# Performance work log

Measured on AMD Instinct MI355X. Metric: run time of the kernel, lower is better.

Reference implementation:

```python
"""Hybrid parallel-branch decoder block (Griffin-style gated merge) with two causal token mixers.

Inputs:
  x          (BATCH, SEQ, D_MODEL)  residual stream
  norm_g     (DEPTH, D_MODEL)       pre-RMSNorm gains
  w_in       (DEPTH, D_MODEL, IN_WIDTH) single combined input projection
  qnorm_a/knorm_a, qnorm_b/knorm_b (DEPTH, HEAD_DIM) QK-norm gains
  sinks_a    (DEPTH, A_Q_HEADS)     learned attention-sink logits of mixer A
  rel_bias   (N_BUCKETS, A_Q_HEADS + B_HEADS) T5 relative-position bias, shared by all layers
  w_proj_a   (DEPTH, A_WIDTH, D_MODEL), w_proj_b (DEPTH, B_WIDTH, D_MODEL) branch projections
  w_out      (DEPTH, D_MODEL, D_MODEL) output projection
Output: (BATCH, SEQ, D_MODEL)

Per layer: h = RMSNorm(x); one projection h @ w_in is split into
  mixer A: sliding-window (128) GQA with per-head sinks, banded 128-blocks, + SiLU gate path
  mixer B: DSA-style indexer top-k sparse attention (gathered keys), + SiLU gate path
  per-channel sigmoid merge gates (one per branch)
  y = x + W_out( g_A * P_A(attnA * silu(zA)) + g_B * P_B(attnB * silu(zB)) )
"""
import math
import jax, jax.numpy as jnp
from jax import lax
import numpy as np

D_MODEL = 1024
BATCH = 8
SEQ = 2048
DEPTH = 1

HEAD_DIM = 64
A_Q_HEADS = 8
A_KV_HEADS = 2
A_GROUPS = A_Q_HEADS // A_KV_HEADS
A_WIDTH = A_Q_HEADS * HEAD_DIM
B_HEADS = 8
B_WIDTH = B_HEADS * HEAD_DIM
IDX_HEADS = 8
IDX_DIM = 32
WINDOW = 128
BLOCK = 128
TOPK_MAX = 256
N_BUCKETS = 32
MAX_DISTANCE = 128
RMS_EPS = 1e-6
SPLIT_SIZES = (
    A_WIDTH,
    A_KV_HEADS * HEAD_DIM,
    A_KV_HEADS * HEAD_DIM,
    A_WIDTH,
    B_WIDTH,
    B_WIDTH,
    B_WIDTH,
    B_WIDTH,
    IDX_HEADS * IDX_DIM,
    IDX_DIM,
    IDX_HEADS,
    2 * D_MODEL,
)
IN_WIDTH = sum(SPLIT_SIZES)


def rms_norm(x, g):
    xf = x.astype(jnp.float32)
    xf = xf * lax.rsqrt(jnp.mean(xf * xf, axis=-1, keepdims=True) + RMS_EPS)
    return (xf * g.astype(jnp.float32)).astype(x.dtype)


def t5_bucket(n):
    """Causal T5 bucket of distance n = t - s (>= 0): 16 exact, 16 log-spaced up to MAX_DISTANCE."""
    n = jnp.maximum(n, 0)
    max_exact = N_BUCKETS // 2
    nf = jnp.maximum(n, 1).astype(jnp.float32)
    large = max_exact + (jnp.log(nf / max_exact) / math.log(MAX_DISTANCE / max_exact)
                         * (N_BUCKETS - max_exact)).astype(jnp.int32)
    large = jnp.minimum(large, N_BUCKETS - 1)
    return jnp.where(n < max_exact, n, large)


def swa_sink_attention(q, k, v, sinks, table_a):
    """q (B,S,HQ,D); k,v (B,S,HKV,D); sinks (HQ,); table_a (N_BUCKETS,HQ) -> (B,S,HQ*D)."""
    B, S = q.shape[0], q.shape[1]
    nb = S // BLOCK
    qb = q.reshape(B, nb, BLOCK, A_KV_HEADS, A_GROUPS, HEAD_DIM)

    def band(t):
        tp = jnp.pad(t, ((0, 0), (BLOCK, 0), (0, 0), (0, 0)))
        prev = tp[:, :S].reshape(B, nb, BLOCK, A_KV_HEADS, HEAD_DIM)
        cur = t.reshape(B, nb, BLOCK, A_KV_HEADS, HEAD_DIM)
        return jnp.concatenate([prev, cur], axis=2)

    kb, vb = band(k), band(v)
    scores = jnp.einsum('bnqhgd,bnkhd->bnhgqk', qb, kb,
                        preferred_element_type=jnp.float32) * (HEAD_DIM ** -0.5)
    t_loc = jnp.arange(BLOCK)[:, None]
    s_loc = jnp.arange(2 * BLOCK)[None, :]
    dist = t_loc + BLOCK - s_loc
    bias = table_a.astype(jnp.float32)[t5_bucket(dist)]
    bias = bias.transpose(2, 0, 1).reshape(A_KV_HEADS, A_GROUPS, BLOCK, 2 * BLOCK)
    blk = jnp.arange(nb)[:, None, None]
    valid = (dist >= 0) & (dist < WINDOW) & (blk * BLOCK - BLOCK + s_loc >= 0)
    scores = jnp.where(valid[None, :, None, None], scores + bias, -jnp.inf)
    sink = jnp.broadcast_to(
        sinks.astype(jnp.float32).reshape(A_KV_HEADS, A_GROUPS)[None, None, :, :, None, None],
        scores.shape[:-1] + (1,))
    probs = jax.nn.softmax(jnp.concatenate([scores, sink], axis=-1), axis=-1)[..., :-1]
    out = jnp.einsum('bnhgqk,bnkhd->bnqhgd', probs.astype(v.dtype), vb)
    return out.reshape(B, S, A_Q_HEADS * HEAD_DIM)


def dsa_attention(q, k, v, q_idx, k_idx, w_idx, table_b):
    """q,k,v (B,S,H,D); q_idx (B,S,HI,DI); k_idx (B,S,DI); w_idx (B,S,HI) -> (B,S,H*D)."""
    B, S = q.shape[0], q.shape[1]
    nb = S // BLOCK
    top_k = min(TOPK_MAX, S // 4)
    k_flat = k.reshape(B, S, B_HEADS * HEAD_DIM)
    v_flat = v.reshape(B, S, B_HEADS * HEAD_DIM)
    key_pos = jnp.arange(S)
    gather = jax.vmap(lambda table, ix: table[ix])

    def one_block(args):
        i, qblk, qiblk, wblk = args
        t = i * BLOCK + jnp.arange(BLOCK)
        dots = jnp.einsum('bqhe,bse->bqhs', qiblk, k_idx,
                          preferred_element_type=jnp.float32) * (IDX_DIM ** -0.5)
        w = wblk.astype(jnp.float32) * (IDX_HEADS ** -0.5)
        score_idx = jnp.einsum('bqh,bqhs->bqs', w, jax.nn.relu(dots))
        causal = key_pos[None, :] <= t[:, None]
        score_idx = jnp.where(causal[None], score_idx, -jnp.inf)
        _, idx = lax.top_k(score_idx, top_k)
        valid = idx <= t[None, :, None]
        kg = gather(k_flat, idx).reshape(B, BLOCK, top_k, B_HEADS, HEAD_DIM)
        vg = gather(v_flat, idx).reshape(B, BLOCK, top_k, B_HEADS, HEAD_DIM)
        sc = jnp.einsum('bqhd,bqkhd->bhqk', qblk, kg,
                        preferred_element_type=jnp.float32) * (HEAD_DIM ** -0.5)
        bias = table_b.astype(jnp.float32)[t5_bucket(t[None, :, None] - idx)]
        sc = jnp.where(valid[:, None], sc + bias.transpose(0, 3, 1, 2), -jnp.inf)
        p = jax.nn.softmax(sc, axis=-1)
        return jnp.einsum('bhqk,bqkhd->bqhd', p.astype(v.dtype), vg)

    def to_blocks(t):
        return jnp.moveaxis(t.reshape((B, nb, BLOCK) + t.shape[2:]), 1, 0)

    outs = lax.map(one_block, (jnp.arange(nb), to_blocks(q), to_blocks(q_idx), to_blocks(w_idx)))
    return jnp.moveaxis(outs, 0, 1).reshape(B, S, B_HEADS * HEAD_DIM)


def setup_inputs(seed: int = 0) -> dict:
    key = jax.random.key(seed)
    ks = jax.random.split(key, 12)
    f32 = jnp.float32
    return {
        "x": jax.random.normal(ks[0], (BATCH, SEQ, D_MODEL), f32),
        "norm_g": 1.0 + 0.05 * jax.random.normal(ks[1], (DEPTH, D_MODEL), f32),
        "w_in": jax.random.normal(ks[2], (DEPTH, D_MODEL, IN_WIDTH), f32) * D_MODEL ** -0.5,
        "qnorm_a": 1.0 + 0.05 * jax.random.normal(ks[3], (DEPTH, HEAD_DIM), f32),
        "knorm_a": 1.0 + 0.05 * jax.random.normal(ks[4], (DEPTH, HEAD_DIM), f32),
        "sinks_a": 0.5 * jax.random.normal(ks[5], (DEPTH, A_Q_HEADS), f32),
        "qnorm_b": 1.0 + 0.05 * jax.random.normal(ks[6], (DEPTH, HEAD_DIM), f32),
        "knorm_b": 1.0 + 0.05 * jax.random.normal(ks[7], (DEPTH, HEAD_DIM), f32),
        "rel_bias": 0.5 * jax.random.normal(ks[8], (N_BUCKETS, A_Q_HEADS + B_HEADS), f32),
        "w_proj_a": jax.random.normal(ks[9], (DEPTH, A_WIDTH, D_MODEL), f32) * A_WIDTH ** -0.5,
        "w_proj_b": jax.random.normal(ks[10], (DEPTH, B_WIDTH, D_MODEL), f32) * B_WIDTH ** -0.5,
        "w_out": jax.random.normal(ks[11], (DEPTH, D_MODEL, D_MODEL), f32) * D_MODEL ** -0.5,
    }


def reference(x, norm_g, w_in, qnorm_a, knorm_a, sinks_a, qnorm_b, knorm_b, rel_bias,
              w_proj_a, w_proj_b, w_out):
    B, S = x.shape[0], x.shape[1]
    offsets = [int(o) for o in np.cumsum(SPLIT_SIZES)[:-1]]
    table_a = rel_bias[:, :A_Q_HEADS]
    table_b = rel_bias[:, A_Q_HEADS:]
    for l in range(DEPTH):
        h = rms_norm(x, norm_g[l])
        proj = jnp.einsum('bsd,de->bse', h, w_in[l])
        (qa, ka, va, za, qb, kb, vb, zb, qi, ki, wi, gates) = jnp.split(proj, offsets, axis=-1)
        qa = rms_norm(qa.reshape(B, S, A_Q_HEADS, HEAD_DIM), qnorm_a[l])
        ka = rms_norm(ka.reshape(B, S, A_KV_HEADS, HEAD_DIM), knorm_a[l])
        va = va.reshape(B, S, A_KV_HEADS, HEAD_DIM)
        ya = swa_sink_attention(qa, ka, va, sinks_a[l], table_a) * jax.nn.silu(za)
        qb = rms_norm(qb.reshape(B, S, B_HEADS, HEAD_DIM), qnorm_b[l])
        kb = rms_norm(kb.reshape(B, S, B_HEADS, HEAD_DIM), knorm_b[l])
        vb = vb.reshape(B, S, B_HEADS, HEAD_DIM)
        qi = qi.reshape(B, S, IDX_HEADS, IDX_DIM)
        yb = dsa_attention(qb, kb, vb, qi, ki, wi, table_b) * jax.nn.silu(zb)
        g = jax.nn.sigmoid(gates.astype(jnp.float32)).astype(x.dtype)
        merged = (g[..., :D_MODEL] * jnp.einsum('bse,ed->bsd', ya, w_proj_a[l])
                  + g[..., D_MODEL:] * jnp.einsum('bse,ed->bsd', yb, w_proj_b[l]))
        x = x + jnp.einsum('bsd,de->bse', merged, w_out[l])
    return x
```

## Files before the change

### kernel.hip

```cpp
#include <hip/hip_runtime.h>
#include <hip/hip_cooperative_groups.h>
#include <cstdio>
#include <cstdint>
namespace cg = cooperative_groups;

#define LAS __attribute__((address_space(3)))
typedef _Float16 h16;
typedef _Float16 h16x2 __attribute__((ext_vector_type(2)));
typedef _Float16 h16x4 __attribute__((ext_vector_type(4)));
typedef _Float16 h16x8 __attribute__((ext_vector_type(8)));
typedef float f32x2 __attribute__((ext_vector_type(2)));
typedef float f32x4 __attribute__((ext_vector_type(4)));
typedef float f32x16 __attribute__((ext_vector_type(16)));
typedef unsigned u32x2 __attribute__((ext_vector_type(2)));
typedef unsigned u32x4 __attribute__((ext_vector_type(4)));
typedef short s16x4 __attribute__((ext_vector_type(4)));

__device__ __forceinline__ unsigned pkh(float lo, float hi) { const f32x2 v = {lo, hi}; const h16x2 h = __builtin_convertvector(v, h16x2); return __builtin_bit_cast(unsigned, h); }
__device__ __forceinline__ float sigmoidf_fast(float g) { g = fminf(fmaxf(g, -30.f), 30.f); return __builtin_amdgcn_rcpf(1.0f + __builtin_amdgcn_exp2f(-1.4426950408889634f * g)); }

constexpr int NBATCH = 8, SEQ = 2048, DM = 1024, MROWS = NBATCH * SEQ, INW = 5672;
constexpr int IDXP = 304;
constexpr float RMS_EPS = 1e-6f, LOG2E = 1.4426950408889634f, QSCALE = 0.125f * 1.4426950408889634f;
constexpr float HSCALE = 16.f, WSCALE = 64.f, INV_HW = 1.0f / (16.f * 64.f);
constexpr size_t MiB = 1u << 20;
constexpr size_t WS_H2 = 0;
constexpr size_t WS_Y = 0, WS_MG = 32 * MiB;
constexpr size_t WS_WIN = 64 * MiB;
constexpr size_t WS_WP = 77 * MiB, WS_WO = 79 * MiB;
constexpr size_t WS_QA = 81 * MiB, WS_KVA = 97 * MiB, WS_ZA = 105 * MiB, WS_QB = 121 * MiB, WS_KB = 137 * MiB, WS_VB = 153 * MiB, WS_ZB = 169 * MiB;
constexpr size_t WS_IDX = 185 * MiB, IDX_BYTES = (size_t)MROWS * IDXP * 4;
constexpr size_t WS_MASK = 242 * MiB;
constexpr size_t WS_CTL = 246 * MiB, CTL_BYTES = 16384;
constexpr size_t WS_END = 247 * MiB;
static_assert(WS_IDX + 3 * IDX_BYTES <= WS_MASK, "ws map");

namespace pg8 {
#define PG8_LAS __attribute__((address_space(3)))
constexpr int BM = 256, BK = 64, HALF = 128, HTB = HALF * BK * 2  , STAGE_BYTES = 8 * HTB, NXCD = 8, WGM = 8;

__host__ __device__ __forceinline__ int lds_byte(int r, int c) { const int st = (r >> 4) * 2 + (c >> 5), rr = r & 15, cc = c & 31, ob = rr * 64 + cc * 2; return st * 1024 + (ob ^ (((ob >> 9) & 1) << 5)); }
__host__ __device__ __forceinline__ void stage_rc(int b, int& R, int& C) { const int st = b / 1024, sb = b % 1024, swz = sb ^ (((sb >> 9) & 1) << 5); R = (st >> 1) * 16 + swz / 64; C = (st & 1) * 32 + (swz % 64) / 2; }
__host__ __device__ __forceinline__ int perm32(int rho) { const int n = rho >> 4, i = rho & 15; return 8 * (i >> 2) + 4 * n + (i & 3); }

struct Unit { int pm, pn; };

struct StaticOrder {
    int nM, nN, nwg, G, c;
    __host__ __device__ void init(int M, int N, int G_, int c_) { nM = M / BM; nN = N / BM; nwg = nM * nN; G = G_; c = c_; }
    __host__ __device__ bool next(int i, Unit& u) const {
        const long L = (long)i * G + c; if (L >= nwg) return false;
        int wgid = (int)L; { const int q = nwg / NXCD, r = nwg % NXCD, xcd = wgid % NXCD, off = wgid / NXCD; wgid = (xcd < r ? xcd * (q + 1) : r * (q + 1) + (xcd - r) * q) + off; }
        const int nig = WGM * nN, gid = wgid / nig, fm = gid * WGM, gsz = (nM - fm) < WGM ? (nM - fm) : WGM;
        u.pm = fm + ((wgid % nig) % gsz); u.pn = (wgid % nig) / gsz; return true;
    }
    __device__ __forceinline__ void a_ready(const Unit&) const {}
    __device__ __forceinline__ void done(const Unit&) const {}
};

struct GemmPlain { const h16* A; const h16* Bt; int lda, K;
    __device__ __forceinline__ const char* aptr(const Unit& u) const { return (const char*)(A + (size_t)u.pm * BM * lda); }
    __device__ __forceinline__ const char* bptr(const Unit& u) const { return (const char*)(Bt + (size_t)u.pn * BM * K); } };
struct GemmIn { const h16* H2; const h16* Wt; int lda, K;
    __device__ __forceinline__ const char* aptr(const Unit& u) const { return (const char*)(H2 + (size_t)u.pm * BM * lda + ((u.pn == 23 || u.pn == 24) ? 0 : 1024)); }
    __device__ __forceinline__ const char* bptr(const Unit& u) const { const int bt = u.pn < 23 ? u.pn : u.pn - 2; return (const char*)(Wt + (size_t)bt * BM * K); } };

struct EpiIn {
    static constexpr bool PERM = true, AFTER_DRAIN = false, MID = false;
    unsigned char* ws; h16* G;
    __device__ __forceinline__ void operator()(const f32x4 (&acc)[2][2][4][2], const Unit& u, int wr, int wc, int fr, int fq) const {
        const int pn = u.pn, row0 = u.pm * BM + wr * 64 + fr, cl = wc * 32 + 8 * fq;
        if (pn < 21) {
            h16* base; int ldc, colt;
            if (pn < 2)       { base = (h16*)(ws + WS_QA);  ldc = 512; colt = pn * 256; }
            else if (pn == 2) { base = (h16*)(ws + WS_KVA); ldc = 256; colt = 0; }
            else if (pn < 5)  { base = (h16*)(ws + WS_ZA);  ldc = 512; colt = (pn - 3) * 256; }
            else if (pn < 7)  { base = (h16*)(ws + WS_QB);  ldc = 512; colt = (pn - 5) * 256; }
            else if (pn < 9)  { base = (h16*)(ws + WS_KB);  ldc = 512; colt = (pn - 7) * 256; }
            else if (pn < 11) { base = (h16*)(ws + WS_VB);  ldc = 512; colt = (pn - 9) * 256; }
            else if (pn < 13) { base = (h16*)(ws + WS_ZB);  ldc = 512; colt = (pn - 11) * 256; }
            else              { base = G;                   ldc = 2048; colt = (pn - 13) * 256; }
#pragma unroll
            for (int ai = 0; ai < 2; ++ai)
#pragma unroll
                for (int m = 0; m < 4; ++m) { h16* rowp = base + (size_t)(row0 + ai * HALF + m * 16) * ldc + colt + cl;
#pragma unroll
                    for (int bj = 0; bj < 2; ++bj) { const f32x4 v0 = acc[ai][bj][m][0] * INV_HW, v1 = acc[ai][bj][m][1] * INV_HW;
                        u32x4 w; w.x = pkh(v0[0], v0[1]); w.y = pkh(v0[2], v0[3]); w.z = pkh(v1[0], v1[1]); w.w = pkh(v1[2], v1[3]);
                        *(u32x4*)(rowp + bj * HALF) = w; } }
        } else {
            const int term = (pn - 21) >> 1, colt = ((pn - 21) & 1) * 256 + cl;
            float* base = (float*)(ws + WS_IDX + (size_t)term * IDX_BYTES);
#pragma unroll
            for (int ai = 0; ai < 2; ++ai)
#pragma unroll
                for (int m = 0; m < 4; ++m) { float* rowp = base + (size_t)(row0 + ai * HALF + m * 16) * IDXP;
#pragma unroll
                    for (int bj = 0; bj < 2; ++bj)
#pragma unroll
                        for (int n = 0; n < 2; ++n) { const int c = colt + bj * HALF + 4 * n; if (c < IDXP) *(f32x4*)(rowp + c) = acc[ai][bj][m][n] * INV_HW; } }
        }
    }
};
struct EpiMerge {
    static constexpr bool PERM = true, AFTER_DRAIN = false, MID = true;
    const h16* G; h16* MG;
    __device__ __forceinline__ void mid(f32x4 (&acc)[2][2][4][2], const Unit& u, int wr, int wc, int fr, int fq) const {
        const int row0 = u.pm * BM + wr * 64 + fr, col0 = u.pn * BM + wc * 32 + 8 * fq;
#pragma unroll
        for (int ai = 0; ai < 2; ++ai)
#pragma unroll
            for (int m = 0; m < 4; ++m) { unsigned ro = (unsigned)(row0 + ai * HALF + m * 16); asm volatile("" : "+v"(ro)); const h16* gp = G + (size_t)ro * 2048 + col0;
#pragma unroll
                for (int bj = 0; bj < 2; ++bj) { const h16x8 ga = *(const h16x8*)(gp + bj * HALF), gb = *(const h16x8*)(gp + 1024 + bj * HALF);
#pragma unroll
                    for (int e = 0; e < 8; ++e) { const float a = fminf(fmaxf((float)ga[e], -30.f), 30.f), b = fminf(fmaxf((float)gb[e], -30.f), 30.f);
                        const float f = (1.0f + __builtin_amdgcn_exp2f(-LOG2E * b)) * __builtin_amdgcn_rcpf(1.0f + __builtin_amdgcn_exp2f(-LOG2E * a));
                        acc[ai][bj][m][e >> 2][e & 3] *= f; } }
                asm volatile("" ::: "memory"); }
    }
    __device__ __forceinline__ void operator()(const f32x4 (&acc)[2][2][4][2], const Unit& u, int wr, int wc, int fr, int fq) const {
        const int row0 = u.pm * BM + wr * 64 + fr, col0 = u.pn * BM + wc * 32 + 8 * fq;
#pragma unroll
// ... 232 lines not shown
    return v;
}
__device__ __forceinline__ int t5_bucket(int n) {
    if (n < 16) return n < 0 ? 0 : n;
    const int l = 16 + (int)(logf((float)n * 0.0625f) / logf(8.0f) * 16.0f);
    return l > 31 ? 31 : l;
}

__device__ __forceinline__ int win_src_col(int n) { return n < 3328 ? n : (n < 5376 ? n + 296 : (n < 5672 ? n - 2048 : -1)); }
template <bool INPROJ>
__device__ __forceinline__ void p0_transpose_item(const float* W, int srcN, int k0, int n0, h16* WT, int ldk, int kdst0, LAS float* scr, int lane, float scale) {
    const int n = n0 + (lane & 31); const int col = INPROJ ? win_src_col(n) : n;
#pragma unroll 8
    for (int i = 0; i < 32; ++i) { const int kk = 2 * i + (lane >> 5); scr[kk * 33 + (lane & 31)] = (col >= 0) ? W[(size_t)(k0 + kk) * srcN + col] * scale : 0.f; }
    LDS_WAIT(); asm volatile("" ::: "memory");
    const int c = lane & 7;
#pragma unroll
    for (int j = 0; j < 4; ++j) { const int nn = (lane >> 3) + 8 * j; const LAS float* s = scr + (8 * c) * 33 + nn;
        float v[8];
#pragma unroll
        for (int e = 0; e < 8; ++e) v[e] = s[e * 33];
        u32x4 o; o.x = pkh(v[0], v[1]); o.y = pkh(v[2], v[3]); o.z = pkh(v[4], v[5]); o.w = pkh(v[6], v[7]);
        *(u32x4*)(WT + (size_t)(n0 + nn) * ldk + kdst0 + k0 + 8 * c) = o;
        if (INPROJ && n0 >= 5376) {
            float r[8];
#pragma unroll
            for (int e = 0; e < 8; ++e) r[e] = v[e] - (float)(h16)v[e];
            u32x4 q; q.x = pkh(r[0], r[1]); q.y = pkh(r[2], r[3]); q.z = pkh(r[4], r[5]); q.w = pkh(r[6], r[7]);
            *(u32x4*)(WT + (size_t)(n0 + nn + 512) * ldk + kdst0 + k0 + 8 * c) = q;
        } }
    LDS_WAIT(); asm volatile("" ::: "memory");
}
__device__ __forceinline__ void p0_norm_row(const float* xrow, const float* g, h16* orow, int lane) {
    f32x4 v[4]; float s = 0.f;
#pragma unroll
    for (int j = 0; j < 4; ++j) { v[j] = *((const f32x4*)xrow + lane + 64 * j); s += (v[j].x * v[j].x + v[j].y * v[j].y) + (v[j].z * v[j].z + v[j].w * v[j].w); }
    const float r = rsqrtf(wave_sum(s) * (1.0f / DM) + RMS_EPS);
#pragma unroll
    for (int j = 0; j < 4; ++j) { const f32x4 gg = *((const f32x4*)g + lane + 64 * j); const f32x4 hv = v[j] * r * gg * HSCALE;
        const h16 h0 = (h16)hv.x, h1 = (h16)hv.y, h2 = (h16)hv.z, h3 = (h16)hv.w;
        u32x2 hi, lo; hi.x = pkh(hv.x, hv.y); hi.y = pkh(hv.z, hv.w);
        lo.x = pkh(hv.x - (float)h0, hv.y - (float)h1); lo.y = pkh(hv.z - (float)h2, hv.w - (float)h3);
        *((u32x2*)(orow + 1024) + lane + 64 * j) = hi; *((u32x2*)orow + lane + 64 * j) = lo; }
}
__device__ __forceinline__ void p0_prologue(Frame& F) {
    LAS float* scr = (LAS float*)(F.lds + F.wave * 16384);
    const int gw = F.vcu * NWAVES + F.wave, NGW = F.G * NWAVES;
    h16* Win = (h16*)(F.ws + WS_WIN); h16* Wp = (h16*)(F.ws + WS_WP); h16* Wo = (h16*)(F.ws + WS_WO);
    constexpr int I_IN = 16 * 184, I_P = 8 * 32, I_O = 16 * 32;
    constexpr int NITEMS = I_IN + 2 * I_P + I_O;
    for (int it = gw; it < NITEMS; it += NGW) {
        int r = it;
        if (r < I_IN) { p0_transpose_item<true>(F.w_in, INW, 64 * (r / 184), 32 * (r % 184), Win, 1024, 0, scr, F.lane, WSCALE); continue; } r -= I_IN;
        if (r < I_P) { p0_transpose_item<false>(F.wpa, DM, 64 * (r / 32), 32 * (r % 32), Wp, 1024, 0, scr, F.lane, 1.f); continue; } r -= I_P;
        if (r < I_P) { p0_transpose_item<false>(F.wpb, DM, 64 * (r / 32), 32 * (r % 32), Wp, 1024, 512, scr, F.lane, 1.f); continue; } r -= I_P;
        p0_transpose_item<false>(F.wout, DM, 64 * (r / 32), 32 * (r % 32), Wo, 1024, 0, scr, F.lane, 1.f);
    }
    h16* H2 = (h16*)(F.ws + WS_H2);
    for (int m = gw; m < MROWS; m += NGW) p0_norm_row(F.x + (size_t)m * DM, F.norm_g, H2 + (size_t)m * 2048, F.lane);
}

__device__ __forceinline__ void headnorm_pass(Frame& F, h16* buf, int pitch, int ncols, const float* gain, float scale) {
    const int cpr = ncols / 8;
    const size_t total = (size_t)MROWS * cpr;
    const size_t gl = (size_t)(F.vcu * NTHREADS + F.tid), NG = (size_t)F.G * NTHREADS;
    const int c8 = (int)(gl & 7);
    float gn[8];
#pragma unroll
    for (int e = 0; e < 8; ++e) gn[e] = gain[c8 * 8 + e] * scale;
    for (size_t ci = gl; ci < total; ci += NG) {
        const size_t row = ci / cpr; const int ch = (int)(ci % cpr);
        h16* p = buf + row * pitch + ch * 8;
        const h16x8 v = *(const h16x8*)p; float f[8]; float ss = 0.f;
#pragma unroll
        for (int e = 0; e < 8; ++e) { f[e] = (float)v[e]; ss += f[e] * f[e]; }
        ss += __shfl_xor(ss, 1); ss += __shfl_xor(ss, 2); ss += __shfl_xor(ss, 4);
        const float r = rsqrtf(ss * (1.0f / 64.0f) + RMS_EPS);
        u32x4 o; o.x = pkh(f[0] * r * gn[0], f[1] * r * gn[1]); o.y = pkh(f[2] * r * gn[2], f[3] * r * gn[3]); o.z = pkh(f[4] * r * gn[4], f[5] * r * gn[5]); o.w = pkh(f[6] * r * gn[6], f[7] * r * gn[7]);
        *(u32x4*)p = o;
    }
}

constexpr size_t WS_QH = 32 * MiB, WS_QL = 40 * MiB, WS_KH = 48 * MiB, WS_KL = 49 * MiB, WS_WI = 50 * MiB;
__device__ __forceinline__ void idx_prepass(Frame& F) {
    const float* I1 = (const float*)(F.ws + WS_IDX); const float* I2 = (const float*)(F.ws + WS_IDX + IDX_BYTES); const float* I3 = (const float*)(F.ws + WS_IDX + 2 * IDX_BYTES);
    const int gw = F.vcu * NWAVES + F.wave, NGW = F.G * NWAVES, l = F.lane;
    for (int m = gw; m < MROWS; m += NGW) {
        if (l < 37) {
            const size_t o = (size_t)m * IDXP + 8 * l;
            const f32x4 a0 = *(const f32x4*)(I1 + o), a1 = *(const f32x4*)(I1 + o + 4), b0 = *(const f32x4*)(I2 + o), b1 = *(const f32x4*)(I2 + o + 4), c0 = *(const f32x4*)(I3 + o), c1 = *(const f32x4*)(I3 + o + 4);
            const f32x4 s0 = (a0 + b0) + c0, s1 = (a1 + b1) + c1;
            if (l < 36) {
                float v[8] = {s0[0] * 16.f, s0[1] * 16.f, s0[2] * 16.f, s0[3] * 16.f, s1[0] * 16.f, s1[1] * 16.f, s1[2] * 16.f, s1[3] * 16.f}; float r[8];
#pragma unroll
                for (int e = 0; e < 8; ++e) r[e] = v[e] - (float)(h16)v[e];
                u32x4 hi, lo; hi.x = pkh(v[0], v[1]); hi.y = pkh(v[2], v[3]); hi.z = pkh(v[4], v[5]); hi.w = pkh(v[6], v[7]);
                lo.x = pkh(r[0], r[1]); lo.y = pkh(r[2], r[3]); lo.z = pkh(r[4], r[5]); lo.w = pkh(r[6], r[7]);
                if (l < 32) { *(u32x4*)((h16*)(F.ws + WS_QH) + (size_t)m * 256 + 8 * l) = hi; *(u32x4*)((h16*)(F.ws + WS_QL) + (size_t)m * 256 + 8 * l) = lo; }
                else { *(u32x4*)((h16*)(F.ws + WS_KH) + (size_t)m * 32 + 8 * (l - 32)) = hi; *(u32x4*)((h16*)(F.ws + WS_KL) + (size_t)m * 32 + 8 * (l - 32)) = lo; }
            } else { float* w = (float*)(F.ws + WS_WI) + (size_t)m * 8; *(f32x4*)w = s0; *(f32x4*)(w + 4) = s1; }
        }
    }
}
constexpr int HROW = 1028;
constexpr int IX_HIST = 0, IX_ST = 66560, IX_OMASK = IX_ST + 1024, IX_TMASK = IX_OMASK + 4096;
__device__ __forceinline__ void idx_item(Frame& F, int b, int g) {
    const int tid = F.tid, lane = F.lane, wid = F.wave, tok = lane & 15, fq = lane >> 4;
    const int t0 = g * 16;
    unsigned* gmask = (unsigned*)(F.ws + WS_MASK) + (size_t)(b * SEQ + t0) * 64;
    if (g < 16) {
        for (int i = tid; i < 1024; i += NTHREADS) { const int tk = i >> 6, w = i & 63, t = t0 + tk, lo = w * 32;
            gmask[i] = (t >= lo + 31) ? 0xffffffffu : (t >= lo ? ((2u << (t - lo)) - 1u) : 0u); }
        return;
    }
    LAS unsigned* hist = (LAS unsigned*)(F.lds + IX_HIST);
    LAS unsigned* st = (LAS unsigned*)(F.lds + IX_ST);
    LAS unsigned* omask = (LAS unsigned*)(F.lds + IX_OMASK);
    LAS unsigned* tmask = (LAS unsigned*)(F.lds + IX_TMASK);
    const int ntile = g + 1;
    const size_t qrow = (size_t)(b * SEQ + t0 + tok);
    h16x8 qhi[8], qlo[8];
#pragma unroll
    for (int h = 0; h < 8; ++h) { qhi[h] = *(const h16x8*)((const h16*)(F.ws + WS_QH) + qrow * 256 + h * 32 + fq * 8); qlo[h] = *(const h16x8*)((const h16*)(F.ws + WS_QL) + qrow * 256 + h * 32 + fq * 8); }
    const f32x4 w0 = *(const f32x4*)((const float*)(F.ws + WS_WI) + qrow * 8), w1 = *(const f32x4*)((const float*)(F.ws + WS_WI) + qrow * 8 + 4);
    const float wv[8] = {w0[0], w0[1], w0[2], w0[3], w1[0], w1[1], w1[2], w1[3]};
    if (tid < 16) { st[96 + tid] = 0xffffffffu; st[112 + tid] = 0u; } if (tid == 0) st[128] = 0u;
    for (int i = tid; i < 2048; i += NTHREADS) omask[i] = 0u;
    unsigned key[16][4];
    unsigned kmin = 0xffffffffu, kmax = 0u;
    h16x8 khn = {}, kln = {};
    const h16* khb = (const h16*)(F.ws + WS_KH) + (size_t)(b * SEQ + tok) * 32 + fq * 8; const h16* klb = (const h16*)(F.ws + WS_KL) + (size_t)(b * SEQ + tok) * 32 + fq * 8;
    if (wid < ntile) { khn = *(const h16x8*)(khb + wid * 512); kln = *(const h16x8*)(klb + wid * 512); }
#pragma unroll
    for (int i = 0; i < 16; ++i) {
        int tile = wid + 8 * i; asm volatile("" : "+s"(tile));
        if (tile < ntile) {
            const h16x8 khi = khn, klo = kln;
            if (tile + 8 < ntile) { unsigned toff = (unsigned)(tile + 8) * (16u * 32u); asm volatile("" : "+v"(toff));
                khn = *(const h16x8*)(khb + toff); kln = *(const h16x8*)(klb + toff); }
            f32x4 sc = {0.f, 0.f, 0.f, 0.f};
#pragma unroll
            for (int h = 0; h < 8; ++h) {
                f32x4 a = __builtin_amdgcn_mfma_f32_16x16x32_f16(khi, qhi[h], (f32x4){0.f, 0.f, 0.f, 0.f}, 0, 0, 0);
                a = __builtin_amdgcn_mfma_f32_16x16x32_f16(khi, qlo[h], a, 0, 0, 0);
                a = __builtin_amdgcn_mfma_f32_16x16x32_f16(klo, qhi[h], a, 0, 0, 0);
#pragma unroll
                for (int r = 0; r < 4; ++r) sc[r] = fmaf(wv[h], fmaxf(a[r], 0.f), sc[r]);
            }
#pragma unroll
            for (int r = 0; r < 4; ++r) { const int s = tile * 16 + 4 * fq + r; const unsigned u = __float_as_uint(sc[r] + 0.0f);
                const unsigned k = (u >> 31) ? ~u : (u | 0x80000000u); const bool valid = s <= t0 + tok;
                key[i][r] = valid ? k : 0u; if (valid) { kmin = min(kmin, k); kmax = max(kmax, k); } }
        } else {
#pragma unroll
            for (int r = 0; r < 4; ++r) key[i][r] = 0u;
        }
    }
    __syncthreads();
    kmin = min(kmin, (unsigned)__shfl_xor((int)kmin, 16)); kmin = min(kmin, (unsigned)__shfl_xor((int)kmin, 32));
    kmax = max(kmax, (unsigned)__shfl_xor((int)kmax, 16)); kmax = max(kmax, (unsigned)__shfl_xor((int)kmax, 32));
    if (fq == 0) { atomicMin((unsigned*)&st[96 + tok], kmin); atomicMax((unsigned*)&st[112 + tok], kmax); }
    __syncthreads();
    if (tid < 16) { const unsigned lo = st[96 + tid], span = st[112 + tid] - lo; st[tid] = lo; st[16 + tid] = span; st[32 + tid] = span >= 1024u ? (unsigned)(22 - __clz((int)span)) : 0u; st[48 + tid] = 256u; }
    for (int round = 0; round < 8; ++round) {
#pragma unroll
        for (int i = 0; i < 9; ++i) { const int o = tid * 16 + i * 8192; if (o < 16 * HROW * 4) *(LAS u32x4*)(F.lds + IX_HIST + o) = (u32x4){0u, 0u, 0u, 0u}; }
        __syncthreads();
        const unsigned done = st[128];
        if (!((done >> tok) & 1u)) {
            const unsigned lo = st[tok], span = st[16 + tok], shift = st[32 + tok];
#pragma unroll
            for (int i = 0; i < 16; ++i) {
                int tile = wid + 8 * i; asm volatile("" : "+s"(tile));
                if (tile < ntile) {
#pragma unroll
                    for (int r = 0; r < 4; ++r) { const unsigned k = key[i][r]; if (k >= lo && k - lo <= span) atomicAdd((unsigned*)&hist[tok * HROW + ((k - lo) >> shift)], 1u); }
                }
            }
        }
        __syncthreads();
#pragma unroll 1
        for (int tt = 0; tt < 2; ++tt) {
            const int tk = 2 * wid + tt;
            if (!((done >> tk) & 1u)) {
                const LAS u32x4* hp = (const LAS u32x4*)(hist + tk * HROW + 16 * lane);
                const u32x4 c0 = hp[0], c1 = hp[1], c2 = hp[2], c3 = hp[3];
                const unsigned cnt[16] = {c0.x, c0.y, c0.z, c0.w, c1.x, c1.y, c1.z, c1.w, c2.x, c2.y, c2.z, c2.w, c3.x, c3.y, c3.z, c3.w};
                unsigned s = 0;
#pragma unroll
                for (int e = 0; e < 16; ++e) s += cnt[e];
                unsigned v = s;
#pragma unroll
                for (int o = 1; o < 64; o <<= 1) { const unsigned tmp = (unsigned)__shfl_down((int)v, o); if (lane + o < 64) v += tmp; }
                const unsigned above = v - s, need = st[48 + tk];
                if (above < need && need <= above + s) {
                    unsigned cum = above, bstar = 0, rr = 0, cb = 0; bool found = false;
#pragma unroll
                    for (int e = 15; e >= 0; --e) { const unsigned c = cnt[e]; if (!found && cum + c >= need) { found = true; bstar = 16u * lane + e; rr = need - cum; cb = c; } if (!found) cum += c; }
                    const unsigned lo = st[tk], shift = st[32 + tk];
                    const unsigned newlo = lo + (bstar << shift);
                    if (cb == rr) { st[64 + tk] = newlo; st[80 + tk] = 0u; atomicOr((unsigned*)&st[128], 1u << tk); }
                    else if (shift == 0u) { st[64 + tk] = newlo; st[80 + tk] = rr; atomicOr((unsigned*)&st[128], 1u << tk); }
                    else { st[tk] = newlo; st[16 + tk] = (1u << shift) - 1u; st[32 + tk] = shift > 10u ? shift - 10u : 0u; st[48 + tk] = rr; }
                }
            }
        }
        __syncthreads();
        if (st[128] == 0xffffu) break;
    }
    {
        const unsigned T = st[64 + tok], tr = st[80 + tok];
#pragma unroll
        for (int i = 0; i < 16; ++i) {
            int tile = wid + 8 * i; asm volatile("" : "+s"(tile));
            if (tile < ntile) {
                unsigned nib = 0u, tnib = 0u;
#pragma unroll
                for (int r = 0; r < 4; ++r) { const unsigned k = key[i][r]; const bool sel = tr ? (k > T) : (k >= T); nib |= sel ? (1u << r) : 0u; tnib |= (tr && k == T) ? (1u << r) : 0u; }
                const int s0 = tile * 16 + 4 * fq;
                if (nib) atomicOr((unsigned*)&omask[tok * 64 + (s0 >> 5)], nib << (s0 & 31));
                if (tnib) atomicOr((unsigned*)&tmask[tok * 64 + (s0 >> 5)], tnib << (s0 & 31));
            }
        }
    }
    __syncthreads();
#pragma unroll 1
    for (int tt = 0; tt < 2; ++tt) {
        const int tk = 2 * wid + tt; const unsigned tr = st[80 + tk];
        if (tr) {
            unsigned w = tmask[tk * 64 + lane]; const unsigned pc = __popc(w);
            unsigned incl = pc;
#pragma unroll
            for (int o = 1; o < 64; o <<= 1) { const unsigned tmp = (unsigned)__shfl_up((int)incl, o); if (lane >= o) incl += tmp; }
            const unsigned before = incl - pc;
            unsigned n = before >= tr ? 0u : min(tr - before, pc), kept = 0u;
            while (n) { const unsigned bit = w & (0u - w); kept |= bit; w ^= bit; --n; }
            if (kept) omask[tk * 64 + lane] |= kept;
        }
    }
    __syncthreads();
    for (int i = tid; i < 1024; i += NTHREADS) gmask[i] = omask[i];
    __syncthreads();
}
__device__ __forceinline__ void p2_norm_phase(Frame& F) { idx_prepass(F); }
__device__ __forceinline__ void p3_index_phase(Frame& F) {
    for (int v = F.vcu; v < 256; v += F.G) {
        const int b = v >> 5, p = v & 31;
#pragma unroll 1
        for (int k = 0; k < 4; ++k) { const int g = (k == 0) ? p : (k == 1) ? 63 - p : (k == 2) ? 64 + p : 127 - p; idx_item(F, b, g); }
    }
}

constexpr int AT_K = 0, AT_KSZ = 64 * 144, AT_V = 2 * AT_KSZ, AT_VSZ = 64 * 192, AT_LUT = AT_V + 2 * AT_VSZ, AT_OST = AT_LUT + 320 * 4, AT_OSTSZ = 32 * 144;
static_assert(AT_OST + 8 * AT_OSTSZ <= RING_BYTES, "attention LDS");
__device__ __forceinline__ s16x4 vtr_read(const LAS unsigned char* p) { return __builtin_amdgcn_ds_read_tr16_b64_v4i16((LAS s16x4*)p); }

template <bool ISB>
__device__ __forceinline__ void attn_unit(Frame& F, int b, int h, int qb) {
    const int tid = F.tid, lane = F.lane, wid = F.wave, q = lane & 31, hi = lane >> 5;
    const int q0 = qb * 256, r0 = q0 + wid * 32, t = r0 + q;
    const size_t row = (size_t)b * SEQ + t;
    const h16* Qp; const h16* Kp; const h16* Vp; const h16* Zp; int kvpitch, ycol;
    if (ISB) { Qp = (const h16*)(F.ws + WS_QB) + h * 64; Kp = (const h16*)(F.ws + WS_KB) + h * 64; Vp = (const h16*)(F.ws + WS_VB) + h * 64; Zp = (const h16*)(F.ws + WS_ZB) + h * 64; kvpitch = 512; ycol = 512 + h * 64; }
    else     { Qp = (const h16*)(F.ws + WS_QA) + h * 64; Kp = (const h16*)(F.ws + WS_KVA) + (h >> 2) * 64; Vp = (const h16*)(F.ws + WS_KVA) + 128 + (h >> 2) * 64; Zp = (const h16*)(F.ws + WS_ZA) + h * 64; kvpitch = 256; ycol = h * 64; }
    const unsigned* mrow = (const unsigned*)(F.ws + WS_MASK) + row * 64;
    LAS float* lut = (LAS float*)(F.lds + AT_LUT);
    for (int i = tid; i < 320; i += NTHREADS) { const int dist = 223 - i; float v;
        if (ISB) v = dist < 0 ? 0.f : F.relb[t5_bucket(dist > 127 ? 127 : dist) * 16 + 8 + h] * LOG2E;
// ... 101 lines not shown
    }
    l_run += __shfl_xor(l_run, 32);
    if (!ISB) l_run += __builtin_amdgcn_exp2f(F.sinks[h] * LOG2E - m_run);
    const float inv = 1.0f / l_run;
    LAS unsigned char* ost = F.lds + AT_OST + wid * AT_OSTSZ;
#pragma unroll
    for (int d1 = 0; d1 < 2; ++d1)
#pragma unroll
        for (int g4 = 0; g4 < 4; ++g4) { u32x2 w; w.x = pkh(o[d1][4 * g4] * inv, o[d1][4 * g4 + 1] * inv); w.y = pkh(o[d1][4 * g4 + 2] * inv, o[d1][4 * g4 + 3] * inv);
            *(LAS u32x2*)(ost + q * 144 + (32 * d1 + 8 * g4 + 4 * hi) * 2) = w; }
    LDS_WAIT(); asm volatile("" ::: "memory");
    h16* Yp = (h16*)(F.ws + WS_Y);
#pragma unroll
    for (int i = 0; i < 4; ++i) { const int rr = i * 8 + (lane >> 3), ch = lane & 7; const size_t grow = (size_t)b * SEQ + r0 + rr;
        const h16x8 ov = *(const LAS h16x8*)(ost + rr * 144 + ch * 16); const h16x8 zv = *(const h16x8*)(Zp + grow * 512 + ch * 8);
        float y[8];
#pragma unroll
        for (int e = 0; e < 8; ++e) { const float z = (float)zv[e]; y[e] = (float)ov[e] * z * sigmoidf_fast(z); }
        u32x4 w; w.x = pkh(y[0], y[1]); w.y = pkh(y[2], y[3]); w.z = pkh(y[4], y[5]); w.w = pkh(y[6], y[7]);
        *(u32x4*)(Yp + grow * 1024 + ycol + ch * 8) = w; }
    __syncthreads();
#undef KNORM
}
__device__ __forceinline__ void p4_attention_phase(Frame& F) {
    for (int v = F.vcu; v < 256; v += F.G) {
        const int bh = v >> 2, j = v & 3, b = bh >> 3, h = bh & 7;
        attn_unit<true>(F, b, h, 7 - j); attn_unit<true>(F, b, h, j);
        attn_unit<false>(F, b, h, 2 * j); attn_unit<false>(F, b, h, 2 * j + 1);
    }
}

struct Args { const float* in[12]; float* out; unsigned char* ws; int ph_lo, ph_hi; };
constexpr int N_PHASES = 7;
__global__ void __launch_bounds__(NTHREADS, 2) mk_fwd(Args args) {
    extern __shared__ __attribute__((aligned(16))) unsigned char lds_raw[];
    cg::grid_group grid = cg::this_grid();
    Frame F;
    F.lds = (LAS unsigned char*)lds_raw;
    F.tid = threadIdx.x; F.lane = F.tid & 63; F.wave = __builtin_amdgcn_readfirstlane(F.tid >> 6);
    F.G = gridDim.x; { const int bx = blockIdx.x; F.vcu = (F.G % 8 == 0) ? (bx % 8) * (F.G / 8) + bx / 8 : bx; }
    F.ws = args.ws;
    F.x = args.in[0]; F.norm_g = args.in[1]; F.w_in = args.in[2]; F.qna = args.in[3]; F.kna = args.in[4]; F.sinks = args.in[5];
    F.qnb = args.in[6]; F.knb = args.in[7]; F.relb = args.in[8]; F.wpa = args.in[9]; F.wpb = args.in[10]; F.wout = args.in[11]; F.out = args.out;
    const int lo = args.ph_lo, hi = args.ph_hi;
    if (lo < 0) grid.sync();
    if (F.tid < 64) ((LAS unsigned*)(F.lds + RING_BYTES))[F.tid] = 0u;
    __syncthreads();
    XcdBarrier bar = xcd_barrier_post((unsigned*)(F.ws + WS_CTL), (volatile LAS unsigned*)(F.lds + RING_BYTES) + 8);
#ifdef ONLY_PH
#define IN(k) ((k) == ONLY_PH && lo <= (k) && (k) < hi)
#else
#define IN(k) (lo <= (k) && (k) < hi)
#endif
#ifdef PROBE_SYNC2
#define SEAM(k) do { if (IN(k) && IN((k) + 1)) { xcd_barrier(bar); xcd_barrier(bar); } } while (0)
#else
#define SEAM(k) do { if (IN(k) && IN((k) + 1)) xcd_barrier(bar); } while (0)
#endif
    if (IN(0)) { p0_prologue(F); }
    SEAM(0);
    if (IN(1)) {
        pg8::GemmIn g{(const h16*)(F.ws + WS_H2), (const h16*)(F.ws + WS_WIN), 2048, 1024};
        pg8::StaticOrder S; S.init(MROWS, 27 * 256, F.G, (int)blockIdx.x);
        pg8::EpiIn E{F.ws, (h16*)F.out};
        pg8::gemm_phase<pg8::EpiIn, pg8::StaticOrder, pg8::GemmIn, true, true>(F.lds, g, S, E);
    }
    SEAM(1);
    if (IN(2)) { p2_norm_phase(F); }
    SEAM(2);
    if (IN(3)) { p3_index_phase(F); }
    SEAM(3);
    if (IN(4)) { p4_attention_phase(F); }
    SEAM(4);
    if (IN(5)) {
        pg8::GemmPlain g{(const h16*)(F.ws + WS_Y), (const h16*)(F.ws + WS_WP), 1024, 1024};
        pg8::StaticOrder S; S.init(MROWS, DM, F.G, (int)blockIdx.x);
        pg8::EpiMerge E{(const h16*)F.out, (h16*)(F.ws + WS_MG)};
        pg8::gemm_phase<pg8::EpiMerge, pg8::StaticOrder, pg8::GemmPlain, true, true>(F.lds, g, S, E);
    }
    SEAM(5);
    if (IN(6)) {
        pg8::GemmPlain g{(const h16*)(F.ws + WS_MG), (const h16*)(F.ws + WS_WO), 1024, 1024};
        pg8::StaticOrder S; S.init(MROWS, DM, F.G, (int)blockIdx.x);
        pg8::EpiOut E{F.x, F.out};
        pg8::gemm_phase<pg8::EpiOut, pg8::StaticOrder, pg8::GemmPlain, true, true>(F.lds, g, S, E);
    }
#undef IN
#undef SEAM
}

extern "C" void kernel_launch(void* const* d_in, const int* in_sizes, int n_in, void* d_out, int out_size, void* d_ws, size_t ws_size, hipStream_t stream) {
    static int grid = 0;
    if (grid == 0) {
        if (n_in != 12 || in_sizes[0] != MROWS * DM || out_size != MROWS * DM || ws_size < WS_END) { fprintf(stderr, "kernel_launch: unexpected problem (n_in %d, ws %zu)\n", n_in, ws_size); grid = -1; return; }
        int dev = 0, cus = 0, per_cu = 0;
        hipGetDevice(&dev); hipDeviceGetAttribute(&cus, hipDeviceAttributeMultiprocessorCount, dev);
        hipFuncSetAttribute((const void*)mk_fwd, hipFuncAttributeMaxDynamicSharedMemorySize, LDS_BYTES);
        hipOccupancyMaxActiveBlocksPerMultiprocessor(&per_cu, (const void*)mk_fwd, NTHREADS, LDS_BYTES);
        (void)hipGetLastError();
        if (per_cu < 1) { fprintf(stderr, "kernel_launch: occupancy query says %d blocks/CU\n", per_cu); per_cu = 1; }
        grid = cus;
        if (grid > 256) grid = 256;
    }
    if (grid < 0) return;
// ... 27 lines not shown
```

Before: 677.7 us.

## Drop split-precision indexer GEMM terms and fold index prepass into projection epilogue

```diff
diff --git a/kernel.hip b/kernel.hip
--- a/kernel.hip
+++ b/kernel.hip
@@ -20,20 +20,18 @@
 __device__ __forceinline__ float sigmoidf_fast(float g) { g = fminf(fmaxf(g, -30.f), 30.f); return __builtin_amdgcn_rcpf(1.0f + __builtin_amdgcn_exp2f(-1.4426950408889634f * g)); }
 
 constexpr int NBATCH = 8, SEQ = 2048, DM = 1024, MROWS = NBATCH * SEQ, INW = 5672;
-constexpr int IDXP = 304;
 constexpr float RMS_EPS = 1e-6f, LOG2E = 1.4426950408889634f, QSCALE = 0.125f * 1.4426950408889634f;
 constexpr float HSCALE = 16.f, WSCALE = 64.f, INV_HW = 1.0f / (16.f * 64.f);
 constexpr size_t MiB = 1u << 20;
-constexpr size_t WS_H2 = 0;
+constexpr size_t WS_H = 0;
 constexpr size_t WS_Y = 0, WS_MG = 32 * MiB;
+constexpr size_t WS_QH = 32 * MiB, WS_QL = 40 * MiB, WS_KH = 48 * MiB, WS_KL = 49 * MiB, WS_WI = 50 * MiB;
 constexpr size_t WS_WIN = 64 * MiB;
 constexpr size_t WS_WP = 77 * MiB, WS_WO = 79 * MiB;
 constexpr size_t WS_QA = 81 * MiB, WS_KVA = 97 * MiB, WS_ZA = 105 * MiB, WS_QB = 121 * MiB, WS_KB = 137 * MiB, WS_VB = 153 * MiB, WS_ZB = 169 * MiB;
-constexpr size_t WS_IDX = 185 * MiB, IDX_BYTES = (size_t)MROWS * IDXP * 4;
-constexpr size_t WS_MASK = 242 * MiB;
-constexpr size_t WS_CTL = 246 * MiB, CTL_BYTES = 16384;
-constexpr size_t WS_END = 247 * MiB;
-static_assert(WS_IDX + 3 * IDX_BYTES <= WS_MASK, "ws map");
+constexpr size_t WS_MASK = 185 * MiB;
+constexpr size_t WS_CTL = 190 * MiB, CTL_BYTES = 16384;
+constexpr size_t WS_END = 191 * MiB;
 
 namespace pg8 {
 #define PG8_LAS __attribute__((address_space(3)))
@@ -61,10 +59,6 @@
 struct GemmPlain { const h16* A; const h16* Bt; int lda, K;
     __device__ __forceinline__ const char* aptr(const Unit& u) const { return (const char*)(A + (size_t)u.pm * BM * lda); }
     __device__ __forceinline__ const char* bptr(const Unit& u) const { return (const char*)(Bt + (size_t)u.pn * BM * K); } };
-struct GemmIn { const h16* H2; const h16* Wt; int lda, K;
-    __device__ __forceinline__ const char* aptr(const Unit& u) const { return (const char*)(H2 + (size_t)u.pm * BM * lda + ((u.pn == 23 || u.pn == 24) ? 0 : 1024)); }
-    __device__ __forceinline__ const char* bptr(const Unit& u) const { const int bt = u.pn < 23 ? u.pn : u.pn - 2; return (const char*)(Wt + (size_t)bt * BM * K); } };
-
 struct EpiIn {
     static constexpr bool PERM = true, AFTER_DRAIN = false, MID = false;
     unsigned char* ws; h16* G;
@@ -89,16 +83,23 @@
                         u32x4 w; w.x = pkh(v0[0], v0[1]); w.y = pkh(v0[2], v0[3]); w.z = pkh(v1[0], v1[1]); w.w = pkh(v1[2], v1[3]);
                         *(u32x4*)(rowp + bj * HALF) = w; } }
         } else {
-            const int term = (pn - 21) >> 1, colt = ((pn - 21) & 1) * 256 + cl;
-            float* base = (float*)(ws + WS_IDX + (size_t)term * IDX_BYTES);
+            const int colt = (pn - 21) * 256 + cl;
 #pragma unroll
             for (int ai = 0; ai < 2; ++ai)
 #pragma unroll
-                for (int m = 0; m < 4; ++m) { float* rowp = base + (size_t)(row0 + ai * HALF + m * 16) * IDXP;
-#pragma unroll
-                    for (int bj = 0; bj < 2; ++bj)
-#pragma unroll
-                        for (int n = 0; n < 2; ++n) { const int c = colt + bj * HALF + 4 * n; if (c < IDXP) *(f32x4*)(rowp + c) = acc[ai][bj][m][n] * INV_HW; } }
+                for (int m = 0; m < 4; ++m) { const size_t r = (size_t)(row0 + ai * HALF + m * 16);
+#pragma unroll
+                    for (int bj = 0; bj < 2; ++bj) { const int j = colt + bj * HALF; const f32x4 v0 = acc[ai][bj][m][0] * INV_HW, v1 = acc[ai][bj][m][1] * INV_HW;
+                        if (j < 288) {
+                            const float v[8] = {v0[0] * 16.f, v0[1] * 16.f, v0[2] * 16.f, v0[3] * 16.f, v1[0] * 16.f, v1[1] * 16.f, v1[2] * 16.f, v1[3] * 16.f}; float d[8];
+#pragma unroll
+                            for (int e = 0; e < 8; ++e) d[e] = v[e] - (float)(h16)v[e];
+                            u32x4 hi, lo; hi.x = pkh(v[0], v[1]); hi.y = pkh(v[2], v[3]); hi.z = pkh(v[4], v[5]); hi.w = pkh(v[6], v[7]);
+                            lo.x = pkh(d[0], d[1]); lo.y = pkh(d[2], d[3]); lo.z = pkh(d[4], d[5]); lo.w = pkh(d[6], d[7]);
+                            if (j < 256) { *(u32x4*)((h16*)(ws + WS_QH) + r * 256 + j) = hi; *(u32x4*)((h16*)(ws + WS_QL) + r * 256 + j) = lo; }
+                            else { *(u32x4*)((h16*)(ws + WS_KH) + r * 32 + (j - 256)) = hi; *(u32x4*)((h16*)(ws + WS_KL) + r * 32 + (j - 256)) = lo; }
+                        } else if (j < 296) { float* w = (float*)(ws + WS_WI) + r * 8; *(f32x4*)w = v0; *(f32x4*)(w + 4) = v1; }
+                    } }
         }
     }
 };
@@ -377,13 +378,7 @@
         for (int e = 0; e < 8; ++e) v[e] = s[e * 33];
         u32x4 o; o.x = pkh(v[0], v[1]); o.y = pkh(v[2], v[3]); o.z = pkh(v[4], v[5]); o.w = pkh(v[6], v[7]);
         *(u32x4*)(WT + (size_t)(n0 + nn) * ldk + kdst0 + k0 + 8 * c) = o;
-        if (INPROJ && n0 >= 5376) {
-            float r[8];
-#pragma unroll
-            for (int e = 0; e < 8; ++e) r[e] = v[e] - (float)(h16)v[e];
-            u32x4 q; q.x = pkh(r[0], r[1]); q.y = pkh(r[2], r[3]); q.z = pkh(r[4], r[5]); q.w = pkh(r[6], r[7]);
-            *(u32x4*)(WT + (size_t)(n0 + nn + 512) * ldk + kdst0 + k0 + 8 * c) = q;
-        } }
+    }
     LDS_WAIT(); asm volatile("" ::: "memory");
 }
 __device__ __forceinline__ void p0_norm_row(const float* xrow, const float* g, h16* orow, int lane) {
@@ -393,10 +388,8 @@
     const float r = rsqrtf(wave_sum(s) * (1.0f / DM) + RMS_EPS);
 #pragma unroll
     for (int j = 0; j < 4; ++j) { const f32x4 gg = *((const f32x4*)g + lane + 64 * j); const f32x4 hv = v[j] * r * gg * HSCALE;
-        const h16 h0 = (h16)hv.x, h1 = (h16)hv.y, h2 = (h16)hv.z, h3 = (h16)hv.w;
-        u32x2 hi, lo; hi.x = pkh(hv.x, hv.y); hi.y = pkh(hv.z, hv.w);
-        lo.x = pkh(hv.x - (float)h0, hv.y - (float)h1); lo.y = pkh(hv.z - (float)h2, hv.w - (float)h3);
-        *((u32x2*)(orow + 1024) + lane + 64 * j) = hi; *((u32x2*)orow + lane + 64 * j) = lo; }
+        u32x2 hi; hi.x = pkh(hv.x, hv.y); hi.y = pkh(hv.z, hv.w);
+        *((u32x2*)orow + lane + 64 * j) = hi; }
 }
 __device__ __forceinline__ void p0_prologue(Frame& F) {
     LAS float* scr = (LAS float*)(F.lds + F.wave * 16384);
@@ -411,52 +404,10 @@
         if (r < I_P) { p0_transpose_item<false>(F.wpb, DM, 64 * (r / 32), 32 * (r % 32), Wp, 1024, 512, scr, F.lane, 1.f); continue; } r -= I_P;
         p0_transpose_item<false>(F.wout, DM, 64 * (r / 32), 32 * (r % 32), Wo, 1024, 0, scr, F.lane, 1.f);
     }
-    h16* H2 = (h16*)(F.ws + WS_H2);
-    for (int m = gw; m < MROWS; m += NGW) p0_norm_row(F.x + (size_t)m * DM, F.norm_g, H2 + (size_t)m * 2048, F.lane);
-}
-
-__device__ __forceinline__ void headnorm_pass(Frame& F, h16* buf, int pitch, int ncols, const float* gain, float scale) {
-    const int cpr = ncols / 8;
-    const size_t total = (size_t)MROWS * cpr;
-    const size_t gl = (size_t)(F.vcu * NTHREADS + F.tid), NG = (size_t)F.G * NTHREADS;
-    const int c8 = (int)(gl & 7);
-    float gn[8];
-#pragma unroll
-    for (int e = 0; e < 8; ++e) gn[e] = gain[c8 * 8 + e] * scale;
-    for (size_t ci = gl; ci < total; ci += NG) {
-        const size_t row = ci / cpr; const int ch = (int)(ci % cpr);
-        h16* p = buf + row * pitch + ch * 8;
-        const h16x8 v = *(const h16x8*)p; float f[8]; float ss = 0.f;
-#pragma unroll
-        for (int e = 0; e < 8; ++e) { f[e] = (float)v[e]; ss += f[e] * f[e]; }
-        ss += __shfl_xor(ss, 1); ss += __shfl_xor(ss, 2); ss += __shfl_xor(ss, 4);
-        const float r = rsqrtf(ss * (1.0f / 64.0f) + RMS_EPS);
-        u32x4 o; o.x = pkh(f[0] * r * gn[0], f[1] * r * gn[1]); o.y = pkh(f[2] * r * gn[2], f[3] * r * gn[3]); o.z = pkh(f[4] * r * gn[4], f[5] * r * gn[5]); o.w = pkh(f[6] * r * gn[6], f[7] * r * gn[7]);
-        *(u32x4*)p = o;
-    }
-}
-
-constexpr size_t WS_QH = 32 * MiB, WS_QL = 40 * MiB, WS_KH = 48 * MiB, WS_KL = 49 * MiB, WS_WI = 50 * MiB;
-__device__ __forceinline__ void idx_prepass(Frame& F) {
-    const float* I1 = (const float*)(F.ws + WS_IDX); const float* I2 = (const float*)(F.ws + WS_IDX + IDX_BYTES); const float* I3 = (const float*)(F.ws + WS_IDX + 2 * IDX_BYTES);
-    const int gw = F.vcu * NWAVES + F.wave, NGW = F.G * NWAVES, l = F.lane;
-    for (int m = gw; m < MROWS; m += NGW) {
-        if (l < 37) {
-            const size_t o = (size_t)m * IDXP + 8 * l;
-            const f32x4 a0 = *(const f32x4*)(I1 + o), a1 = *(const f32x4*)(I1 + o + 4), b0 = *(const f32x4*)(I2 + o), b1 = *(const f32x4*)(I2 + o + 4), c0 = *(const f32x4*)(I3 + o), c1 = *(const f32x4*)(I3 + o + 4);
-            const f32x4 s0 = (a0 + b0) + c0, s1 = (a1 + b1) + c1;
-            if (l < 36) {
-                float v[8] = {s0[0] * 16.f, s0[1] * 16.f, s0[2] * 16.f, s0[3] * 16.f, s1[0] * 16.f, s1[1] * 16.f, s1[2] * 16.f, s1[3] * 16.f}; float r[8];
-#pragma unroll
-                for (int e = 0; e < 8; ++e) r[e] = v[e] - (float)(h16)v[e];
-                u32x4 hi, lo; hi.x = pkh(v[0], v[1]); hi.y = pkh(v[2], v[3]); hi.z = pkh(v[4], v[5]); hi.w = pkh(v[6], v[7]);
-                lo.x = pkh(r[0], r[1]); lo.y = pkh(r[2], r[3]); lo.z = pkh(r[4], r[5]); lo.w = pkh(r[6], r[7]);
-                if (l < 32) { *(u32x4*)((h16*)(F.ws + WS_QH) + (size_t)m * 256 + 8 * l) = hi; *(u32x4*)((h16*)(F.ws + WS_QL) + (size_t)m * 256 + 8 * l) = lo; }
-                else { *(u32x4*)((h16*)(F.ws + WS_KH) + (size_t)m * 32 + 8 * (l - 32)) = hi; *(u32x4*)((h16*)(F.ws + WS_KL) + (size_t)m * 32 + 8 * (l - 32)) = lo; }
-            } else { float* w = (float*)(F.ws + WS_WI) + (size_t)m * 8; *(f32x4*)w = s0; *(f32x4*)(w + 4) = s1; }
-        }
-    }
-}
+    h16* Hb = (h16*)(F.ws + WS_H);
+    for (int m = gw; m < MROWS; m += NGW) p0_norm_row(F.x + (size_t)m * DM, F.norm_g, Hb + (size_t)m * 1024, F.lane);
+}
+
 constexpr int HROW = 1028;
 constexpr int IX_HIST = 0, IX_ST = 66560, IX_OMASK = IX_ST + 1024, IX_TMASK = IX_OMASK + 4096;
 __device__ __forceinline__ void idx_item(Frame& F, int b, int g) {
@@ -485,6 +436,10 @@
     unsigned kmin = 0xffffffffu, kmax = 0u;
     h16x8 khn = {}, kln = {};
     const h16* khb = (const h16*)(F.ws + WS_KH) + (size_t)(b * SEQ + tok) * 32 + fq * 8; const h16* klb = (const h16*)(F.ws + WS_KL) + (size_t)(b * SEQ + tok) * 32 + fq * 8;
+#ifdef DUP_MFMA
+#pragma unroll 1
+    for (int rep_ = 0; rep_ < 2; ++rep_) {
+#endif
     if (wid < ntile) { khn = *(const h16x8*)(khb + wid * 512); kln = *(const h16x8*)(klb + wid * 512); }
 #pragma unroll
     for (int i = 0; i < 16; ++i) {
@@ -511,6 +466,15 @@
             for (int r = 0; r < 4; ++r) key[i][r] = 0u;
         }
     }
+#ifdef DUP_MFMA
+    }
+#endif
+#ifdef DUP_SEL
+#pragma unroll 1
+    for (int rep_ = 0; rep_ < 2; ++rep_) {
+    __syncthreads();
+    if (tid < 16) { st[96 + tid] = 0xffffffffu; st[112 + tid] = 0u; } if (tid == 0) st[128] = 0u;
+#endif
     __syncthreads();
     kmin = min(kmin, (unsigned)__shfl_xor((int)kmin, 16)); kmin = min(kmin, (unsigned)__shfl_xor((int)kmin, 32));
     kmax = max(kmax, (unsigned)__shfl_xor((int)kmax, 16)); kmax = max(kmax, (unsigned)__shfl_xor((int)kmax, 32));
@@ -523,7 +487,8 @@
         __syncthreads();
         const unsigned done = st[128];
         if (!((done >> tok) & 1u)) {
-            const unsigned lo = st[tok], span = st[16 + tok], shift = st[32 + tok];
+            unsigned lo = st[tok], span = st[16 + tok], shift = st[32 + tok];
+            asm volatile("s_waitcnt lgkmcnt(0)" : "+v"(lo), "+v"(span), "+v"(shift));
 #pragma unroll
             for (int i = 0; i < 16; ++i) {
                 int tile = wid + 8 * i; asm volatile("" : "+s"(tile));
@@ -533,6 +498,21 @@
                 }
             }
         }
+#ifdef DUP_HIST
+        if (!((done >> tok) & 1u)) {
+            unsigned lo = st[tok], span = st[16 + tok], shift = st[32 + tok];
+            asm volatile("s_waitcnt lgkmcnt(0)" : "+v"(lo), "+v"(span), "+v"(shift));
+            LAS unsigned* dummy = (LAS unsigned*)(F.lds + 77824);
+#pragma unroll
+            for (int i = 0; i < 16; ++i) {
+                int tile = wid + 8 * i; asm volatile("" : "+s"(tile));
+                if (tile < ntile) {
+#pragma unroll
+                    for (int r = 0; r < 4; ++r) { const unsigned k = key[i][r]; if (k >= lo && k - lo <= span) atomicAdd((unsigned*)&dummy[tok * 516 + (((k - lo) >> shift) & 511u)], 1u); }
+                }
+            }
+        }
+#endif
         __syncthreads();
 #pragma unroll 1
         for (int tt = 0; tt < 2; ++tt) {
@@ -563,8 +543,12 @@
         __syncthreads();
         if (st[128] == 0xffffu) break;
     }
+#ifdef DUP_SEL
+    }
+#endif
     {
-        const unsigned T = st[64 + tok], tr = st[80 + tok];
+        unsigned T = st[64 + tok], tr = st[80 + tok];
+        asm volatile("s_waitcnt lgkmcnt(0)" : "+v"(T), "+v"(tr));
 #pragma unroll
         for (int i = 0; i < 16; ++i) {
             int tile = wid + 8 * i; asm volatile("" : "+s"(tile));
@@ -597,8 +581,7 @@
     for (int i = tid; i < 1024; i += NTHREADS) gmask[i] = omask[i];
     __syncthreads();
 }
-__device__ __forceinline__ void p2_norm_phase(Frame& F) { idx_prepass(F); }
-__device__ __forceinline__ void p3_index_phase(Frame& F) {
+__device__ __forceinline__ void p2_index_phase(Frame& F) {
     for (int v = F.vcu; v < 256; v += F.G) {
         const int b = v >> 5, p = v & 31;
 #pragma unroll 1
@@ -746,7 +729,7 @@
     __syncthreads();
 #undef KNORM
 }
-__device__ __forceinline__ void p4_attention_phase(Frame& F) {
+__device__ __forceinline__ void p3_attention_phase(Frame& F) {
     for (int v = F.vcu; v < 256; v += F.G) {
         const int bh = v >> 2, j = v & 3, b = bh >> 3, h = bh & 7;
         attn_unit<true>(F, b, h, 7 - j); attn_unit<true>(F, b, h, j);
@@ -755,7 +738,7 @@
 }
 
 struct Args { const float* in[12]; float* out; unsigned char* ws; int ph_lo, ph_hi; };
-constexpr int N_PHASES = 7;
+constexpr int N_PHASES = 6;
 __global__ void __launch_bounds__(NTHREADS, 2) mk_fwd(Args args) {
     extern __shared__ __attribute__((aligned(16))) unsigned char lds_raw[];
     cg::grid_group grid = cg::this_grid();
@@ -784,26 +767,24 @@
     if (IN(0)) { p0_prologue(F); }
     SEAM(0);
     if (IN(1)) {
-        pg8::GemmIn g{(const h16*)(F.ws + WS_H2), (const h16*)(F.ws + WS_WIN), 2048, 1024};
-        pg8::StaticOrder S; S.init(MROWS, 27 * 256, F.G, (int)blockIdx.x);
+        pg8::GemmPlain g{(const h16*)(F.ws + WS_H), (const h16*)(F.ws + WS_WIN), 1024, 1024};
+        pg8::StaticOrder S; S.init(MROWS, 23 * 256, F.G, (int)blockIdx.x);
         pg8::EpiIn E{F.ws, (h16*)F.out};
-        pg8::gemm_phase<pg8::EpiIn, pg8::StaticOrder, pg8::GemmIn, true, true>(F.lds, g, S, E);
+        pg8::gemm_phase<pg8::EpiIn, pg8::StaticOrder, pg8::GemmPlain, true, true>(F.lds, g, S, E);
     }
     SEAM(1);
-    if (IN(2)) { p2_norm_phase(F); }
+    if (IN(2)) { p2_index_phase(F); }
     SEAM(2);
-    if (IN(3)) { p3_index_phase(F); }
+    if (IN(3)) { p3_attention_phase(F); }
     SEAM(3);
-    if (IN(4)) { p4_attention_phase(F); }
-    SEAM(4);
-    if (IN(5)) {
+    if (IN(4)) {
         pg8::GemmPlain g{(const h16*)(F.ws + WS_Y), (const h16*)(F.ws + WS_WP), 1024, 1024};
         pg8::StaticOrder S; S.init(MROWS, DM, F.G, (int)blockIdx.x);
         pg8::EpiMerge E{(const h16*)F.out, (h16*)(F.ws + WS_MG)};
         pg8::gemm_phase<pg8::EpiMerge, pg8::StaticOrder, pg8::GemmPlain, true, true>(F.lds, g, S, E);
     }
-    SEAM(5);
-    if (IN(6)) {
+    SEAM(4);
+    if (IN(5)) {
         pg8::GemmPlain g{(const h16*)(F.ws + WS_MG), (const h16*)(F.ws + WS_WO), 1024, 1024};
         pg8::StaticOrder S; S.init(MROWS, DM, F.G, (int)blockIdx.x);
         pg8::EpiOut E{F.x, F.out};
```

New measurement: 615.4 us. -9.2%, faster.
